# Kernel tuning notes

Measured on AMD Instinct MI355X. Metric: run time of the kernel, lower is better.

Reference implementation:

```python
"""Hybrid bidirectional encoder trunk: DEPTH layers, each = [parallel head-group token mixer] + [conv gated MLP],
sandwich RMSNorm around both sub-layers and adaLN shift/scale/gate from a per-sequence conditioning vector.
Token mixer head groups (all read one normalised input through one combined projection, outputs concatenated
into one output projection):
  A: windowed GQA (|i-j|<=128) with learned per-head sink logit, T5 relative bias, banded blocks
  B: short gated convolution  y = B * dwconv3(C * h)
  C: multi-head latent attention (low-rank q / kv, decoupled rotary key), dense, swept in 128-query blocks
  D: dilated windowed attention, three (window, dilation) head groups, keys gathered by stride, combined
     per position by softmax denominators; T5 relative bias on true distances
Inputs : x (BATCH, SEQ, D_MODEL) f32, c (BATCH, D_MODEL) f32, positions (BATCH, SEQ) int32, per-layer
         parameters stacked on a leading DEPTH axis, one T5 bias table (32, 16) shared by all layers.
Output : (BATCH, SEQ, D_MODEL).
"""
import math
import jax, jax.numpy as jnp
from jax import lax
import numpy as np

D_MODEL = 1024
BATCH = 8
SEQ = 4096
DEPTH = 4

HEAD_DIM = 64
A_Q_HEADS = 4
A_KV_HEADS = 2
A_RADIUS = 128
B_WIDTH = 256
SHORT_CONV = 3
C_HEADS = 4
C_Q_RANK = 256
C_KV_RANK = 128
C_NOPE_DIM = 64
C_ROPE_DIM = 32
C_V_DIM = 64
C_Q_BLOCK = 128
ROPE_THETA = 10000.0
D_HEADS = 4
D_PATTERNS = ((128, 1), (512, 4), (2048, 16))
REL_BUCKETS = 32
REL_MAX_DISTANCE = 1024
N_BIAS_HEADS = A_Q_HEADS + D_HEADS * len(D_PATTERNS)
MIX_WIDTH = A_Q_HEADS * HEAD_DIM + B_WIDTH + C_HEADS * C_V_DIM + D_HEADS * HEAD_DIM
IN_SPLITS = (A_Q_HEADS * HEAD_DIM, A_KV_HEADS * HEAD_DIM, A_KV_HEADS * HEAD_DIM,
             B_WIDTH, B_WIDTH, B_WIDTH,
             C_Q_RANK, C_KV_RANK, C_ROPE_DIM) + (D_HEADS * HEAD_DIM,) * (3 * len(D_PATTERNS))
IN_WIDTH = sum(IN_SPLITS)
D_FF = ((8 * D_MODEL // 3 + 127) // 128) * 128
FFN_CONV = 3
EPS = 1e-6
NEG = -1e30


def rms_norm(x, g):
    x32 = x.astype(jnp.float32)
    y = x32 * lax.rsqrt(jnp.mean(x32 * x32, axis=-1, keepdims=True) + EPS)
    return (y * g.astype(jnp.float32)).astype(x.dtype)


def dwconv3(x, w):
    xp = jnp.pad(x, ((0, 0), (1, 1), (0, 0)))
    return xp[:, :-2] * w[0] + xp[:, 1:-1] * w[1] + xp[:, 2:] * w[2]


def t5_bucket(rel):
    half = REL_BUCKETS // 2
    max_exact = half // 2
    n = jnp.abs(rel)
    n_f = jnp.maximum(n, 1).astype(jnp.float32)
    large = max_exact + (jnp.log(n_f / max_exact) / math.log(REL_MAX_DISTANCE / max_exact)
                         * (half - max_exact)).astype(jnp.int32)
    large = jnp.minimum(large, half - 1)
    return jnp.where(rel > 0, half, 0) + jnp.where(n < max_exact, n, large)


def band_bias(table, radius, stride):
    qi = jnp.arange(radius)[:, None]
    kj = jnp.arange(3 * radius)[None, :]
    rel = (kj - radius - qi) * stride
    return jnp.transpose(table[t5_bucket(rel)], (2, 0, 1))


def banded_attention(q, k, v, bias, sink, return_lse):
    '''Bidirectional windowed attention |i-j| <= R, blocks of R queries against 3R keys.
    q (N, L, H, Dh); k, v (N, L, Hk, Dh); bias (H, R, 3R); sink (H,) or None.
    Returns out (N, L, H, Dh) [, lse (N, L, H) f32].'''
    n, L, H, dh = q.shape
    hk = k.shape[2]
    g = H // hk
    R = bias.shape[1]
    nb = -(-L // R)
    Lp = nb * R
    qb = jnp.pad(q, ((0, 0), (0, Lp - L), (0, 0), (0, 0))).reshape(n, nb, R, hk, g, dh)

    def windows(t):
        tp = jnp.pad(t, ((0, 0), (R, Lp - L + R), (0, 0), (0, 0))).reshape(n, nb + 2, R, hk, dh)
        return jnp.concatenate([tp[:, :-2], tp[:, 1:-1], tp[:, 2:]], axis=2)

    kw, vw = windows(k), windows(v)
    s = jnp.einsum('nbqhgd,nbjhd->nbhgqj', qb, kw, preferred_element_type=jnp.float32) * (dh ** -0.5)
    s = s + bias.astype(jnp.float32).reshape(hk, g, R, 3 * R)
    qpos = jnp.arange(Lp).reshape(nb, R, 1)
    kpos = qpos[:, :1] - R + jnp.arange(3 * R)
    valid = (jnp.abs(kpos - qpos) <= R) & (kpos >= 0) & (kpos < L)
    s = jnp.where(valid[None, :, None, None], s, NEG)
    m = jnp.max(s, axis=-1)
    if sink is not None:
        sk = sink.astype(jnp.float32).reshape(1, 1, hk, g, 1)
        m = jnp.maximum(m, sk)
    p = jnp.exp(s - m[..., None])
    den = jnp.sum(p, axis=-1)
    if sink is not None:
        den = den + jnp.exp(sk - m)
    o = jnp.einsum('nbhgqj,nbjhd->nbqhgd', p, vw.astype(jnp.float32)) / jnp.moveaxis(den, -1, 2)[..., None]
    o = o.reshape(n, Lp, H, dh)[:, :L].astype(q.dtype)
    if not return_lse:
        return o
    lse = jnp.moveaxis(m + jnp.log(den), -1, 2).reshape(n, Lp, H)[:, :L]
    return o, lse


def to_strided(t, d):
    b, s, h, dh = t.shape
    return jnp.swapaxes(t.reshape(b, s // d, d, h, dh), 1, 2).reshape(b * d, s // d, h, dh)


def from_strided(t, batch, d):
    L = t.shape[1]
    rest = t.shape[2:]
    return jnp.swapaxes(t.reshape((batch, d, L) + rest), 1, 2).reshape((batch, L * d) + rest)


def rope(t, cos, sin):
    t1, t2 = jnp.split(t, 2, axis=-1)
    cos = cos.astype(t.dtype)
    sin = sin.astype(t.dtype)
    return jnp.concatenate([t1 * cos - t2 * sin, t2 * cos + t1 * sin], axis=-1)


def mla_attention(q_nope, q_rope, k_nope, k_rope, v):
    b, s, h, _ = q_nope.shape
    nq = s // C_Q_BLOCK
    scale = (C_NOPE_DIM + C_ROPE_DIM) ** -0.5

    def block(args):
        qn, qr = args
        sc = (jnp.einsum('bqhd,bkhd->bhqk', qn, k_nope, preferred_element_type=jnp.float32)
              + jnp.einsum('bqhr,bkr->bhqk', qr, k_rope, preferred_element_type=jnp.float32)) * scale
        p = jax.nn.softmax(sc, axis=-1)
        return jnp.einsum('bhqk,bkhd->bqhd', p.astype(v.dtype), v)

    qn_b = jnp.swapaxes(q_nope.reshape(b, nq, C_Q_BLOCK, h, C_NOPE_DIM), 0, 1)
    qr_b = jnp.swapaxes(q_rope.reshape(b, nq, C_Q_BLOCK, h, C_ROPE_DIM), 0, 1)
    o = lax.map(block, (qn_b, qr_b))
    return jnp.swapaxes(o, 0, 1).reshape(b, s, h * C_V_DIM)


def setup_inputs(seed: int = 0) -> dict:
    key = jax.random.key(seed)
    ks = jax.random.split(key, 18)
    f32 = jnp.float32

    def nrm(k, shape, scale):
        return jax.random.normal(k, shape, f32) * scale

    L = DEPTH
    return {
        'x': nrm(ks[0], (BATCH, SEQ, D_MODEL), 1.0),
        'c': nrm(ks[1], (BATCH, D_MODEL), 1.0),
        'positions': jnp.tile(jnp.arange(SEQ, dtype=jnp.int32)[None, :], (BATCH, 1)),
        'rel_bias': nrm(ks[2], (REL_BUCKETS, N_BIAS_HEADS), 0.5),
        'w_mod': nrm(ks[3], (L, D_MODEL, 6 * D_MODEL), 0.5 * D_MODEL ** -0.5),
        'b_mod': nrm(ks[4], (L, 6 * D_MODEL), 0.01),
        'norm_g': 1.0 + nrm(ks[5], (L, 4, D_MODEL), 0.1),
        'w_in': nrm(ks[6], (L, D_MODEL, IN_WIDTH), D_MODEL ** -0.5),
        'a_sink': nrm(ks[7], (L, A_Q_HEADS), 0.5),
        'b_conv': nrm(ks[8], (L, SHORT_CONV, B_WIDTH), SHORT_CONV ** -0.5),
        'c_norm_q': 1.0 + nrm(ks[9], (L, C_Q_RANK), 0.1),
        'c_norm_kv': 1.0 + nrm(ks[10], (L, C_KV_RANK), 0.1),
        'c_w_uq': nrm(ks[11], (L, C_Q_RANK, C_HEADS * (C_NOPE_DIM + C_ROPE_DIM)), C_Q_RANK ** -0.5),
        'c_w_ukv': nrm(ks[12], (L, C_KV_RANK, C_HEADS * (C_NOPE_DIM + C_V_DIM)), C_KV_RANK ** -0.5),
        'w_out': nrm(ks[13], (L, MIX_WIDTH, D_MODEL), MIX_WIDTH ** -0.5),
        'w_up': nrm(ks[14], (L, D_MODEL, 2 * D_FF), D_MODEL ** -0.5),
        'ffn_conv': nrm(ks[15], (L, FFN_CONV, 2 * D_FF), FFN_CONV ** -0.5),
        'w_down': nrm(ks[16], (L, D_FF, D_MODEL), D_FF ** -0.5),
    }


def reference(x, c, positions, rel_bias, w_mod, b_mod, norm_g, w_in, a_sink, b_conv, c_norm_q, c_norm_kv,
              c_w_uq, c_w_ukv, w_out, w_up, ffn_conv, w_down):
    b, s, _ = x.shape
    bias_a = band_bias(rel_bias[:, :A_Q_HEADS], A_RADIUS, 1)
    bias_d = [band_bias(rel_bias[:, A_Q_HEADS + i * D_HEADS:A_Q_HEADS + (i + 1) * D_HEADS], (w // 2) // d, d)
              for i, (w, d) in enumerate(D_PATTERNS)]
    half = C_ROPE_DIM // 2
    inv_freq = ROPE_THETA ** (-jnp.arange(half, dtype=jnp.float32) / half)
    ang = positions.astype(jnp.float32)[..., None] * inv_freq
    cos, sin = jnp.cos(ang), jnp.sin(ang)
    split_idx = [int(i) for i in np.cumsum(IN_SPLITS)[:-1]]
    c_act = jax.nn.silu(c)

    for l in range(DEPTH):
        mod = (c_act @ w_mod[l] + b_mod[l])[:, None, :]
        sh1, sc1, g1, sh2, sc2, g2 = jnp.split(mod, 6, axis=-1)

        h = rms_norm(x, norm_g[l, 0]) * (1 + sc1) + sh1
        parts = jnp.split(h @ w_in[l], split_idx, axis=-1)
        aq, ak, av, bb, bc, bh, cq, ckv, ckr = parts[:9]
        dqkv = parts[9:]

        oa = banded_attention(aq.reshape(b, s, A_Q_HEADS, HEAD_DIM), ak.reshape(b, s, A_KV_HEADS, HEAD_DIM),
                              av.reshape(b, s, A_KV_HEADS, HEAD_DIM), bias_a, a_sink[l], False).reshape(b, s, -1)

        ob = bb * dwconv3(bc * bh, b_conv[l])

        q = (rms_norm(cq, c_norm_q[l]) @ c_w_uq[l]).reshape(b, s, C_HEADS, C_NOPE_DIM + C_ROPE_DIM)
        kv = (rms_norm(ckv, c_norm_kv[l]) @ c_w_ukv[l]).reshape(b, s, C_HEADS, C_NOPE_DIM + C_V_DIM)
        q_rope = rope(q[..., C_NOPE_DIM:], cos[:, :, None, :], sin[:, :, None, :])
        k_rope = rope(ckr, cos, sin)
        oc = mla_attention(q[..., :C_NOPE_DIM], q_rope, kv[..., :C_NOPE_DIM], k_rope, kv[..., C_NOPE_DIM:])

        outs, lses = [], []
        for i, (w, d) in enumerate(D_PATTERNS):
            qd, kd, vd = (to_strided(t.reshape(b, s, D_HEADS, HEAD_DIM), d) for t in dqkv[3 * i:3 * i + 3])
            o, lse = banded_attention(qd, kd, vd, bias_d[i], None, True)
            outs.append(from_strided(o, b, d))
            lses.append(from_strided(lse, b, d))
        wts = jax.nn.softmax(jnp.stack(lses), axis=0)
        od = jnp.sum(jnp.stack(outs).astype(jnp.float32) * wts[..., None], axis=0).astype(x.dtype).reshape(b, s, -1)

        y = jnp.concatenate([oa, ob, oc, od], axis=-1) @ w_out[l]
        x = x + g1 * rms_norm(y, norm_g[l, 1])

        h = rms_norm(x, norm_g[l, 2]) * (1 + sc2) + sh2
        u = dwconv3(h @ w_up[l], ffn_conv[l])
        ug, uv = jnp.split(u, 2, axis=-1)
        y = (jax.nn.gelu(ug, approximate=True) * uv) @ w_down[l]
        x = x + g2 * rms_norm(y, norm_g[l, 3])
    return x
```

## Files before the change

kernel.hip:

```cpp
#include <hip/hip_runtime.h>
#include <hip/hip_cooperative_groups.h>
#include <cstdio>
#include <cstdint>
namespace cg = cooperative_groups;

#define LAS __attribute__((address_space(3)))
typedef unsigned short bf16_t;
typedef short bf16x8 __attribute__((ext_vector_type(8)));
typedef short s16x4 __attribute__((ext_vector_type(4)));
typedef float f32x4 __attribute__((ext_vector_type(4)));
typedef float f32x2 __attribute__((ext_vector_type(2)));
typedef float f32x16 __attribute__((ext_vector_type(16)));
typedef unsigned u32x4 __attribute__((ext_vector_type(4)));
typedef unsigned u32x2 __attribute__((ext_vector_type(2)));
typedef __bf16 bf16x2_t __attribute__((ext_vector_type(2)));

constexpr int NB = 8, SEQ = 4096, T = NB * SEQ, DM = 1024, NIN = 4096, DFF = 2816, DEPTH = 4;
constexpr int NTHREADS = 512, NWAVES = 8;
constexpr float EPS = 1e-6f, LOG2E = 1.4426950408889634f;
constexpr int PRM = 1280;
constexpr size_t HM_OFF = (size_t)T * PRM;
constexpr int UP0 = 1536, UP1 = 1280, ULD = 3072;

constexpr size_t MiB = 1u << 20;
// ... 595 lines not shown
                const s16x4 hi1 = __builtin_bit_cast(s16x4, __builtin_amdgcn_ds_read_tr16_b64_v4i16((LAS s16x4*)(vp + 8 * BW_VP + 64)));
                o0 = __builtin_amdgcn_mfma_f32_32x32x16_bf16(__builtin_shufflevector(lo0, hi0, 0, 1, 2, 3, 4, 5, 6, 7), xs, o0, 0, 0, 0);
                o1 = __builtin_amdgcn_mfma_f32_32x32x16_bf16(__builtin_shufflevector(lo1, hi1, 0, 1, 2, 3, 4, 5, 6, 7), xs, o1, 0, 0, 0);
            }
    }
#undef BW_LOAD
    {
        int qidx2 = u.q0 + 32 * wid + r; asm volatile("" : "+v"(qidx2));
        const float inv = 1.f / l;
        store_row_t21(u.O + (size_t)qidx2 * u.opitch, o0, o1, inv, h);
        if (u.LSE && h == 0) u.LSE[(size_t)qidx2 * u.lsepitch] = m + __builtin_amdgcn_logf(l);
    }
    __syncthreads();
}

struct Args { const void* in[18]; float* out; unsigned char* ws; };

__device__ __forceinline__ void tr_item(const float* W, int ldw, int k0, int n0, bf16_t* D, int ldd, int drow0, int dk0, LAS float* scr, int lane) {
    if (W) {
        float tv_[32];
#pragma unroll
        for (int i = 0; i < 32; ++i) { const int kk = 2 * i + (lane >> 5); tv_[i] = W[(size_t)(k0 + kk) * ldw + n0 + (lane & 31)]; }
#pragma unroll
        for (int i = 0; i < 32; ++i) { const int kk = 2 * i + (lane >> 5); scr[kk * 33 + (lane & 31)] = tv_[i]; }
    }
    asm volatile("s_waitcnt lgkmcnt(0)" ::: "memory");
    const int c = lane & 7;
#pragma unroll
    for (int j = 0; j < 4; ++j) { const int n = (lane >> 3) + 8 * j; const LAS float* s = scr + (8 * c) * 33 + n;
        unsigned z_ = 0u; asm volatile("" : "+v"(z_)); u32x4 o = {z_, z_, z_, z_};
        if (W) { o.x = pk2(s[0 * 33], s[1 * 33]); o.y = pk2(s[2 * 33], s[3 * 33]); o.z = pk2(s[4 * 33], s[5 * 33]); o.w = pk2(s[6 * 33], s[7 * 33]); }
        *(u32x4*)(D + (size_t)(drow0 + n) * ldd + dk0 + 8 * c) = o; }
    asm volatile("s_waitcnt lgkmcnt(0)" ::: "memory");
}

__device__ __forceinline__ void convert_weights(const float* w_in_, const float* w_uq_, const float* w_ukv_, const float* w_out_, const float* w_up_, const float* w_down_, unsigned char* ws_, int l, LAS unsigned char* lds, int gw, int NGW, int wave, int lane) {
    LAS float* scr = (LAS float*)(lds + wave * 16384);
    unsigned char* ws = ws_;
    const float* w_in = w_in_ + (size_t)l * 1024 * 4000;
    const float* w_uq = w_uq_ + (size_t)l * 256 * 384;
    const float* w_ukv = w_ukv_ + (size_t)l * 128 * 512;
    const float* w_out = w_out_ + (size_t)l * 1024 * 1024;
    const float* w_up = w_up_ + (size_t)l * 1024 * 5632;
    const float* w_down = w_down_ + (size_t)l * 2816 * 1024;
    constexpr int I_IN = 16 * 125, I_OUT = 16 * 32, I_UP = 16 * 176, I_DOWN = 44 * 32, I_MLA = 6 * 32;
    constexpr int NIT = I_IN + I_OUT + I_UP + I_DOWN + I_MLA;
    for (int it = gw; it < NIT; it += NGW) {
        int r = it;
        if (r < I_UP) { const int kb = r / 176, nb = r % 176; const int n0 = 32 * nb;
            int drow; { const int c = n0 < 2816 ? n0 : n0 - 2816; drow = 256 * (c >> 7) + (c & 127) + (n0 < 2816 ? 0 : 128); }
            tr_item(w_up, 5632, 64 * kb, n0, (bf16_t*)(ws + W_UP), 1024, drow, 64 * kb, scr, lane); continue; } r -= I_UP;
        if (r < I_IN) { const int kb = r / 125, nb = r % 125; tr_item(w_in, 4000, 64 * kb, 32 * nb, (bf16_t*)(ws + W_IN), 1024, 32 * nb + (32 * nb >= 1696 ? 96 : 0), 64 * kb, scr, lane); continue; } r -= I_IN;
        if (r < I_DOWN) { const int kb = r / 32, nb = r % 32; tr_item(w_down, 1024, 64 * kb, 32 * nb, (bf16_t*)(ws + W_DOWN), 2816, 32 * nb, 64 * kb, scr, lane); continue; } r -= I_DOWN;
        if (r < I_OUT) { const int kb = r / 32, nb = r % 32; tr_item(w_out, 1024, 64 * kb, 32 * nb, (bf16_t*)(ws + W_OUT), 1024, 32 * nb, 64 * kb, scr, lane); continue; } r -= I_OUT;
        { const int kb = r / 32, nb = r % 32, n0 = 32 * nb; const float* W = nullptr; int ldw = 0, k0 = 0, sn0 = 0;
          if (n0 < 384) { if (kb < 4) { W = w_uq; ldw = 384; k0 = 64 * kb; sn0 = n0; } }
          else if (n0 < 896) { if (kb >= 4) { W = w_ukv; ldw = 512; k0 = 64 * (kb - 4);
                  if (n0 < 640) { const int hk = (n0 - 384) / 64, e0 = (n0 - 384) % 64; sn0 = hk * 128 + e0; } else { const int hv = (n0 - 640) / 64, e0 = (n0 - 640) % 64; sn0 = hv * 128 + 64 + e0; } } }
          tr_item(W, ldw, k0, sn0, (bf16_t*)(ws + W_MLA), 384, n0, 64 * kb, scr, lane); }
    }
}

template <int NR, bool XIN16 = false, bool XOUT16 = false>
__device__ __forceinline__ void row_pass(int row, int rstride, const float* xin, const bf16_t* y, const float* gate, const float* gainY, float* xout,
                                         const float* gainH, const float* sc, const float* sh, bf16_t* hout, int lane) {
    f32x4 xv[NR][4]; f32x4 yv[NR][4];
#pragma unroll
    for (int q = 0; q < NR; ++q) {
        if (XIN16) { const u32x2* xr = (const u32x2*)((const bf16_t*)xin + (size_t)(row + q * rstride) * DM) + lane;
#pragma unroll
            for (int j = 0; j < 4; ++j) xv[q][j] = unpack4(xr[64 * j]); }
        else { const f32x4* xr = (const f32x4*)(xin + (size_t)(row + q * rstride) * DM) + lane;
#pragma unroll
            for (int j = 0; j < 4; ++j) xv[q][j] = xr[64 * j]; } }
    if (y) {
#pragma unroll
        for (int q = 0; q < NR; ++q) { const u32x2* yr = (const u32x2*)(y + (size_t)(row + q * rstride) * DM) + lane;
#pragma unroll
            for (int j = 0; j < 4; ++j) yv[q][j] = unpack4(yr[64 * j]); }
        f32x4 g[4], gy[4];
#pragma unroll
        for (int j = 0; j < 4; ++j) { g[j] = ((const f32x4*)gate)[lane + 64 * j]; gy[j] = ((const f32x4*)gainY)[lane + 64 * j]; }
        float ss[NR];
#pragma unroll
        for (int q = 0; q < NR; ++q) { ss[q] = 0.f;
#pragma unroll
            for (int j = 0; j < 4; ++j) ss[q] += (yv[q][j][0] * yv[q][j][0] + yv[q][j][1] * yv[q][j][1]) + (yv[q][j][2] * yv[q][j][2] + yv[q][j][3] * yv[q][j][3]); }
#pragma unroll
        for (int o = 1; o < 64; o <<= 1) {
#pragma unroll
            for (int q = 0; q < NR; ++q) ss[q] += __shfl_xor(ss[q], o); }
#pragma unroll
        for (int q = 0; q < NR; ++q) { const float rstd = rsqrtf(ss[q] * (1.f / DM) + EPS);
            if (XOUT16) { u32x2* xo = (u32x2*)((bf16_t*)xout + (size_t)(row + q * rstride) * DM) + lane;
#pragma unroll
                for (int j = 0; j < 4; ++j) { xv[q][j] = xv[q][j] + g[j] * (yv[q][j] * rstd * gy[j]); xo[64 * j] = pack4(xv[q][j]); xv[q][j] = unpack4(pack4(xv[q][j])); } }
            else { f32x4* xo = (f32x4*)(xout + (size_t)(row + q * rstride) * DM) + lane;
#pragma unroll
                for (int j = 0; j < 4; ++j) { xv[q][j] = xv[q][j] + g[j] * (yv[q][j] * rstd * gy[j]); xo[64 * j] = xv[q][j]; } } }
    }
    if (hout) {
        f32x4 gh[4], s1[4], s0[4];
#pragma unroll
        for (int j = 0; j < 4; ++j) { gh[j] = ((const f32x4*)gainH)[lane + 64 * j]; s1[j] = ((const f32x4*)sc)[lane + 64 * j]; s0[j] = ((const f32x4*)sh)[lane + 64 * j]; }
        float ss[NR];
#pragma unroll
        for (int q = 0; q < NR; ++q) { ss[q] = 0.f;
#pragma unroll
            for (int j = 0; j < 4; ++j) ss[q] += (xv[q][j][0] * xv[q][j][0] + xv[q][j][1] * xv[q][j][1]) + (xv[q][j][2] * xv[q][j][2] + xv[q][j][3] * xv[q][j][3]); }
#pragma unroll
        for (int o = 1; o < 64; o <<= 1) {
#pragma unroll
            for (int q = 0; q < NR; ++q) ss[q] += __shfl_xor(ss[q], o); }
#pragma unroll
        for (int q = 0; q < NR; ++q) { const float rstd = rsqrtf(ss[q] * (1.f / DM) + EPS);
            u32x2* ho = (u32x2*)(hout + (size_t)(row + q * rstride) * DM) + lane;
#pragma unroll
            for (int j = 0; j < 4; ++j) { const f32x4 hv = (xv[q][j] * rstd * gh[j]) * (1.f + s1[j]) + s0[j]; ho[64 * j] = pack4(hv); } }
    }
}

__device__ __forceinline__ int t5_bucket(int rel) {
    const int n = rel < 0 ? -rel : rel;
    int v;
    if (n < 8) v = n; else { int lg = 8 + (int)(__builtin_amdgcn_logf((float)n * 0.125f) * (8.f / 7.f)); v = lg < 15 ? lg : 15; }
    return (rel > 0 ? 16 : 0) + v;
}


#define XB_TMO      128
#define XB_XCNT(j)  (256  + 64 * (j))
#define XB_XSUB(j)  (1280 + 64 * (j))
#define XB_XGEN(j)  (2304 + 64 * (j))
#define XB_TOP      3328
#define XB_TOPGEN   3392
#define XCD_BAR_WORDS 3456
#define XB_SPIN_CAP (1u << 22)
__device__ __forceinline__ unsigned xb_ld(unsigned* p)              { return __hip_atomic_load(p, __ATOMIC_RELAXED, __HIP_MEMORY_SCOPE_AGENT); }
__device__ __forceinline__ unsigned xb_add(unsigned* p, unsigned v) { return __hip_atomic_fetch_add(p, v, __ATOMIC_RELAXED, __HIP_MEMORY_SCOPE_AGENT); }
__device__ __forceinline__ unsigned xb_xcc_id() { return (unsigned)__builtin_amdgcn_s_getreg((3 << 11) | 20) & 0xFu; }
#define XB_SPIN(cond, bar) do { unsigned _sp = 0; while (cond) { __builtin_amdgcn_s_sleep(1); \
    if ((++_sp & 255u) == 0u) { if (xb_ld(&(bar)[XB_TMO])) break; if (_sp > XB_SPIN_CAP) { atomicAdd(&(bar)[XB_TMO], 1u); break; } } } } while (0)
__device__ __forceinline__ void xcd_barrier_complete(unsigned* bar, unsigned x, unsigned& nloc, unsigned& nx) {
    const unsigned G = gridDim.x;
    unsigned sum, cnt, mine, sp = 0u;
    for (;;) {
        sum = 0u; cnt = 0u; mine = 0u;
#pragma unroll
        for (unsigned j = 0; j < 16; ++j) { const unsigned c = xb_ld(&bar[XB_XCNT(j)]); sum += c; cnt += (c > 0u) ? 1u : 0u; mine = (j == x) ? c : mine; }
        if (sum == G) break;
        __builtin_amdgcn_s_sleep(1);
        if ((++sp & 255u) == 0u) { if (xb_ld(&bar[XB_TMO])) break; if (sp > XB_SPIN_CAP) { atomicAdd(&bar[XB_TMO], 1u); break; } }
    }
    nloc = mine > 0u ? mine : 1u; nx = cnt > 0u ? cnt : 1u;
}
__device__ __forceinline__ void xcd_barrier(unsigned* bar, volatile LAS unsigned* st) {
    asm volatile("s_waitcnt vmcnt(0)" ::: "memory");
    __syncthreads();
    if (threadIdx.x == 0) {
        __builtin_amdgcn_s_waitcnt(0);
        const unsigned x = xb_xcc_id();
        unsigned nloc = st[0], nx = st[1];
        if (nloc == 0u) { xcd_barrier_complete(bar, x, nloc, nx); st[0] = nloc; st[1] = nx; }
        const unsigned old = xb_add(&bar[XB_XSUB(x)], 1u);
        const unsigned gen = old / nloc;
        if (old + 1u == (gen + 1u) * nloc) {
            __builtin_amdgcn_fence(__ATOMIC_RELEASE, "agent");
            asm volatile("s_waitcnt vmcnt(0)" ::: "memory");
            const unsigned og = xb_add(&bar[XB_TOP], 1u);
            const unsigned tg = og / nx;
            if (og + 1u == (tg + 1u) * nx) xb_add(&bar[XB_TOPGEN], 1u);
            else XB_SPIN(xb_ld(&bar[XB_TOPGEN]) == tg, bar);
            __builtin_amdgcn_fence(__ATOMIC_ACQUIRE, "agent");
            xb_add(&bar[XB_XGEN(x)], 1u);
            asm volatile("s_waitcnt vmcnt(0)" ::: "memory");
        } else {
            XB_SPIN(xb_ld(&bar[XB_XGEN(x)]) == gen, bar);
            __builtin_amdgcn_fence(__ATOMIC_ACQUIRE, "agent");
            asm volatile("s_waitcnt vmcnt(0)" ::: "memory");
        }
    }
    __syncthreads();
}
typedef const __attribute__((address_space(4))) Args* CArgsP;
__device__ __forceinline__ CArgsP largs() { CArgsP p = (CArgsP)__builtin_amdgcn_kernarg_segment_ptr(); asm volatile("" : "+s"(p)); return p; }
__device__ __forceinline__ int otid() { int t = threadIdx.x; asm volatile("" : "+v"(t)); return t; }
__global__ void __launch_bounds__(NTHREADS) mega(Args a) {
    extern __shared__ __attribute__((aligned(16))) unsigned char lds_raw[];
    LAS unsigned char* lds = (LAS unsigned char*)lds_raw;
    cg::grid_group grid = cg::this_grid();
    volatile LAS unsigned* bst = (volatile LAS unsigned*)(lds + 131072);
    if (threadIdx.x < 2) bst[threadIdx.x] = 0u;
    __syncthreads();
    if (gridDim.x == 0x7fffffffu) grid.sync();
    { CArgsP ap0 = largs(); unsigned* bar0 = (unsigned*)ap0->ws; if (threadIdx.x == 0) (void)xb_add(&bar0[XB_XCNT(xb_xcc_id())], 1u); }
#define GSYNC() do { CArgsP apb_ = largs(); xcd_barrier((unsigned*)apb_->ws, bst); } while (0)
    const int G = gridDim.x, bid = blockIdx.x;
    const int NGW = G * NWAVES, NGT = G * NTHREADS;
#define PHASE_IDS() const int tid = otid(), lane = tid & 63, wave = __builtin_amdgcn_readfirstlane(tid >> 6); const int gw = bid * NWAVES + wave; const int gt = bid * NTHREADS + tid; (void)gw; (void)gt; (void)lane; PTRS()
#define PTRS() CArgsP ap_ = largs(); unsigned char* ws = ap_->ws; const float* x_in = (const float*)ap_->in[0]; const float* c_in = (const float*)ap_->in[1]; const int* positions = (const int*)ap_->in[2]; const float* rel_bias = (const float*)ap_->in[3]; const float* w_mod = (const float*)ap_->in[4]; const float* b_mod = (const float*)ap_->in[5]; const float* norm_g = (const float*)ap_->in[6]; const float* a_sink = (const float*)ap_->in[8]; const float* b_conv = (const float*)ap_->in[9]; const float* c_norm_q = (const float*)ap_->in[10]; const float* c_norm_kv = (const float*)ap_->in[11]; const float* ffn_conv = (const float*)ap_->in[16]; float* MOD = (float*)(ws + WS_MOD); float* CS = (float*)(ws + WS_CS); float* LUTA = (float*)(ws + WS_LUT); float* LUTD = LUTA + 4 * 257; bf16_t* HB = (bf16_t*)(ws + WS_HB); bf16_t* PROJ = (bf16_t*)(ws + WS_PROJ); bf16_t* UB = (bf16_t*)(ws + WS_PROJ); bf16_t* ACT = (bf16_t*)(ws + WS_ACT); bf16_t* MIX = (bf16_t*)(ws + WS_MIX); bf16_t* DPART = (bf16_t*)(ws + WS_DPART); bf16_t* KR = (bf16_t*)(ws + WS_KR); float* LSEB = (float*)(ws + WS_LSE); float* xout = ap_->out; (void)ws; (void)x_in; (void)c_in; (void)positions; (void)rel_bias; (void)w_mod; (void)b_mod; (void)norm_g; (void)a_sink; (void)b_conv; (void)c_norm_q; (void)c_norm_kv; (void)ffn_conv; (void)MOD; (void)CS; (void)LUTA; (void)LUTD; (void)HB; (void)PROJ; (void)UB; (void)ACT; (void)MIX; (void)DPART; (void)KR; (void)LSEB; (void)xout

    { PHASE_IDS();
    LAS float* sl = (LAS float*)(lds + 65536);
    for (int i = tid; i < 8 * 1024; i += NTHREADS) { const float cv = c_in[i]; sl[i] = cv * __builtin_amdgcn_rcpf(1.f + __builtin_amdgcn_exp2f(-cv * LOG2E)); }
    __syncthreads();
    for (int it = gw; it < DEPTH * 24 * 16; it += NGW) {
        const int l = it / 384, rem = it % 384, cb = rem >> 4, kc = rem & 15;
        const int col = cb * 256 + 4 * lane;
        const float* w = w_mod + ((size_t)l * 1024 + kc * 64) * 6144 + col;
        f32x4 acc[8];
#pragma unroll
        for (int b = 0; b < 8; ++b) acc[b] = (f32x4){0.f, 0.f, 0.f, 0.f};
        for (int k0 = 0; k0 < 64; k0 += 8) {
            f32x4 wv[8];
#pragma unroll
            for (int k = 0; k < 8; ++k) wv[k] = *(const f32x4*)(w + (size_t)(k0 + k) * 6144);
#pragma unroll
            for (int k = 0; k < 8; ++k)
#pragma unroll
                for (int b = 0; b < 8; ++b) acc[b] += wv[k] * sl[b * 1024 + kc * 64 + k0 + k];
        }
        float* MP = (float*)(ws + WS_ACT);
#pragma unroll
        for (int b = 0; b < 8; ++b) *(f32x4*)(MP + (((size_t)l * 16 + kc) * 8 + b) * 6144 + col) = acc[b];
    }
    __syncthreads();
    convert_weights((const float*)ap_->in[7], (const float*)ap_->in[12], (const float*)ap_->in[13], (const float*)ap_->in[14], (const float*)ap_->in[15], (const float*)ap_->in[17], ws, 0, lds, gw, NGW, wave, lane);
    for (int i = gt; i < T * 16; i += NGT) {
        const int row = i >> 4, j = i & 15;
        const float invf = __builtin_amdgcn_exp2f(-(float)j * (13.287712379549449f / 16.f));
        const float ang = (float)positions[row] * invf;
        const double rev = (double)ang * 0.15915494309189535;
        const float fr = (float)(rev - __builtin_rint(rev));
        CS[(size_t)row * 32 + j] = __builtin_amdgcn_cosf(fr);
        CS[(size_t)row * 32 + 16 + j] = __builtin_amdgcn_sinf(fr);
    }
    if (bid == 0) {
        for (int i = tid; i < 4 * 257; i += NTHREADS) { const int hd = i / 257, rel = i % 257 - 128; LUTA[i] = rel_bias[t5_bucket(rel) * 16 + hd] * LOG2E; }
        for (int i = tid; i < 12 * 129; i += NTHREADS) { const int gh = i / 129, ri = i % 129 - 64, g = gh >> 2, hd = gh & 3; const int d = (g == 0) ? 1 : (g == 1 ? 4 : 16);
            LUTD[i] = rel_bias[t5_bucket(ri * d) * 16 + 4 + 4 * g + hd] * LOG2E; }
    }
    }
    GSYNC();
    { PHASE_IDS(); const float* MP = (const float*)(ws + WS_ACT);
      for (int i = gt; i < DEPTH * 8 * 6144; i += NGT) { const int l = i / (8 * 6144), rem = i % (8 * 6144), b = rem / 6144, col = rem % 6144;
          float s = b_mod[l * 6144 + col];
#pragma unroll
          for (int kc = 0; kc < 16; ++kc) s += MP[(((size_t)l * 16 + kc) * 8 + b) * 6144 + col];
          MOD[i] = s; } }
    GSYNC();
    { PHASE_IDS();
    for (int row = 2 * gw; row < T; row += 2 * NGW) {
        const int b = row >> 12; const float* md = MOD + (size_t)b * 6144;
        row_pass<2>(row, 1, x_in, nullptr, nullptr, nullptr, nullptr, norm_g, md + 1024, md, HB, lane);
    } }
    GSYNC();

    for (int l = 0; l < DEPTH; ++l) {
        { PTRS(); pg8::Gemm g{HB, (const bf16_t*)(ws + W_IN), T, NIN, 1024, 1024}; pg8::StaticOrder S; S.init(T, NIN, G, bid);
          pg8::EpiProj E{PROJ}; pg8::gemm_phase<pg8::EpiProj, true>(lds, g, S, E); }
        GSYNC();
        { PHASE_IDS();
        const f32x4 gq = ((const f32x4*)(c_norm_q + l * 256))[lane];
        const f32x2 gk = ((const f32x2*)(c_norm_kv + l * 128))[lane];
        const float* bw = b_conv + (size_t)l * 3 * 256;
        const f32x4 w0 = ((const f32x4*)bw)[lane], w1 = ((const f32x4*)(bw + 256))[lane], w2 = ((const f32x4*)(bw + 512))[lane];
        for (int row0 = 4 * gw; row0 < T; row0 += 4 * NGW) {
            bf16_t* pr = PROJ + (size_t)row0 * PRM;
            const int s0 = row0 & (SEQ - 1);
            u32x2 cqw[4]; unsigned ckw[4]; u32x2 bbw[4]; u32x2 bcw[6], bhw[6];
#pragma unroll
            for (int q = 0; q < 4; ++q) { cqw[q] = ((const u32x2*)(pr + (size_t)q * PRM + 768))[lane]; ckw[q] = ((const unsigned*)(pr + (size_t)q * PRM + 1024))[lane];
                bbw[q] = ((const u32x2*)(pr + (size_t)q * PRM + 0))[lane]; }
#pragma unroll
            for (int k = 0; k < 6; ++k) { const bool ok = (k == 0) ? (s0 > 0) : ((k == 5) ? (s0 + 4 < SEQ) : true);
                bcw[k] = (u32x2){0u, 0u}; bhw[k] = bcw[k];
                if (ok) { bcw[k] = ((const u32x2*)(pr + (ptrdiff_t)(k - 1) * PRM + 256))[lane]; bhw[k] = ((const u32x2*)(pr + (ptrdiff_t)(k - 1) * PRM + 512))[lane]; } }
            const int rq = lane >> 4, ri = lane & 15;
            const float t1 = bf1(pr[(size_t)rq * PRM + 1152 + ri]), t2 = bf1(pr[(size_t)rq * PRM + 1168 + ri]);
            const float cs_ = CS[(size_t)(row0 + rq) * 32 + ri], sn = CS[(size_t)(row0 + rq) * 32 + 16 + ri];
            f32x4 cqv[4]; float kv0[4], kv1[4], ssq[4], ssk[4];
#pragma unroll
            for (int q = 0; q < 4; ++q) { cqv[q] = unpack4(cqw[q]); kv0[q] = bf_lo(ckw[q]); kv1[q] = bf_hi(ckw[q]);
                ssq[q] = (cqv[q][0] * cqv[q][0] + cqv[q][1] * cqv[q][1]) + (cqv[q][2] * cqv[q][2] + cqv[q][3] * cqv[q][3]); ssk[q] = kv0[q] * kv0[q] + kv1[q] * kv1[q]; }
#pragma unroll
            for (int o = 1; o < 64; o <<= 1) {
#pragma unroll
                for (int q = 0; q < 4; ++q) { ssq[q] += __shfl_xor(ssq[q], o); ssk[q] += __shfl_xor(ssk[q], o); } }
#pragma unroll
            for (int q = 0; q < 4; ++q) {
                const float rq_ = rsqrtf(ssq[q] * (1.f / 256.f) + EPS), rk_ = rsqrtf(ssk[q] * (1.f / 128.f) + EPS);
                ((u32x2*)(pr + (size_t)q * PRM + 768))[lane] = pack4(cqv[q] * rq_ * gq);
                ((unsigned*)(pr + (size_t)q * PRM + 1024))[lane] = pk2(kv0[q] * rk_ * gk[0], kv1[q] * rk_ * gk[1]);
            }
            KR[(size_t)(row0 + rq) * 32 + ri] = (bf16_t)(pk2(t1 * cs_ - t2 * sn, 0.f) & 0xffffu);
            KR[(size_t)(row0 + rq) * 32 + 16 + ri] = (bf16_t)(pk2(t2 * cs_ + t1 * sn, 0.f) & 0xffffu);
            f32x4 prod[6];
#pragma unroll
            for (int k = 0; k < 6; ++k) prod[k] = unpack4(bcw[k]) * unpack4(bhw[k]);
#pragma unroll
            for (int q = 0; q < 4; ++q) { const f32x4 ob = unpack4(bbw[q]) * (prod[q] * w0 + prod[q + 1] * w1 + prod[q + 2] * w2);
                ((u32x2*)(MIX + (size_t)(row0 + q) * 1024 + 256))[lane] = pack4(ob); }
        } }
        GSYNC();
        { PTRS(); pg8::Gemm g{PROJ + 768, (const bf16_t*)(ws + W_MLA), T, 1024, 384, PRM}; pg8::StaticOrder S; S.init(T, 1024, G, bid);
          pg8::EpiMla E{HB, 1024, CS, 0.10206207261596575f * LOG2E}; pg8::gemm_phase<pg8::EpiMla, true>(lds, g, S, E); }
        GSYNC();
        { PHASE_IDS();
        if (wave >= 4) __builtin_amdgcn_s_setprio(1);
        for (int ui = bid; ui < 5 * 512; ui += G) {
            const int kind = ui >> 9, idx = ui & 511;
            const int bb = idx >> 6, rem = idx & 63, head = rem >> 4, rr = rem & 15;
            AU u;
            if (kind == 0) {
                const size_t hrow = (size_t)(bb * 4 + head) * SEQ;
                u.Q = HB + hrow * 96; u.qpitch = 96; u.K1 = HB + (size_t)T * 384 + hrow * 64; u.k1pitch = 64; u.K2 = KR + (size_t)bb * SEQ * 32; u.k2pitch = 32;
                u.V = HB + (size_t)T * 640 + hrow * 64; u.vpitch = 64; u.O = MIX + (size_t)bb * SEQ * 1024 + 512 + head * 64; u.opitch = 1024; u.LSE = nullptr; u.lsepitch = 0; u.lut = nullptr;
                u.R = 1 << 20; u.q0 = 256 * rr; u.kt_lo = 0; u.kt_hi = 64; u.sc = 0.10206207261596575f * LOG2E; u.m0 = -1e30f; u.l0 = 0.f;
                attn_unit_c(lds, u, tid, wave, lane);
            } else {
                int Ls;
                if (kind == 1) {
                    const bf16_t* hmb = PROJ + HM_OFF;
                    u.Q = hmb + ((size_t)(bb * 4 + head) * SEQ) * 64; u.qpitch = 64;
                    u.K1 = hmb + (size_t)T * 256 + ((size_t)(bb * 4 + (head >> 1)) * SEQ) * 64; u.k1pitch = 64;
                    u.V = hmb + (size_t)T * 256 + ((size_t)(bb * 4 + 2 + (head >> 1)) * SEQ) * 64; u.vpitch = 64;
                    u.O = MIX + (size_t)bb * SEQ * 1024 + head * 64; u.opitch = 1024; u.LSE = nullptr; u.lsepitch = 0; u.lut = LUTA + head * 257;
                    u.R = 128; u.q0 = 256 * rr; Ls = SEQ; u.m0 = a_sink[l * 4 + head] * LOG2E; u.l0 = 1.f;
                } else {
                    const int g = kind - 2, d = (g == 0) ? 1 : (g == 1 ? 4 : 16);
                    const int res = rr % d, qb = rr / d; Ls = SEQ / d;
                    const size_t brow = (size_t)bb * SEQ + res;
                    { const bf16_t* hmb = PROJ + HM_OFF; const size_t hoff = ((size_t)(bb * 4 + head) * SEQ + (size_t)res * Ls) * 64;
                      u.Q = hmb + (size_t)(2 + 3 * g) * T * 256 + hoff; u.K1 = hmb + (size_t)(3 + 3 * g) * T * 256 + hoff; u.V = hmb + (size_t)(4 + 3 * g) * T * 256 + hoff;
                      u.qpitch = 64; u.k1pitch = 64; u.vpitch = 64; }
                    u.O = DPART + (size_t)g * T * 256 + brow * 256 + head * 64; u.opitch = d * 256; u.LSE = LSEB + (size_t)g * T * 4 + brow * 4 + head; u.lsepitch = 4 * d;
                    u.lut = LUTD + (g * 4 + head) * 129; u.R = 64; u.q0 = 256 * qb; u.m0 = -1e30f; u.l0 = 0.f;
                }
                u.K2 = nullptr; u.k2pitch = 0; u.sc = 0.125f * LOG2E;
                const int lo = (u.q0 - u.R) >> 6, hi = ((u.q0 + 255 + u.R) >> 6) + 1;
                u.kt_lo = lo < 0 ? 0 : lo; u.kt_hi = hi > (Ls >> 6) ? (Ls >> 6) : hi;
                attn_unit_w(lds, u, tid, wave, lane);
            }
        }
        __builtin_amdgcn_s_setprio(0); }
        GSYNC();
        { PHASE_IDS();
        const int hd = lane >> 4;
        for (int row0 = 4 * gw; row0 < T; row0 += 4 * NGW) {
            float lse[4][3]; u32x2 dv[4][3];
#pragma unroll
            for (int q = 0; q < 4; ++q)
#pragma unroll
                for (int g = 0; g < 3; ++g) { lse[q][g] = LSEB[(size_t)g * T * 4 + (size_t)(row0 + q) * 4 + hd]; dv[q][g] = ((const u32x2*)(DPART + (size_t)g * T * 256 + (size_t)(row0 + q) * 256))[lane]; }
#pragma unroll
            for (int q = 0; q < 4; ++q) {
                const float mx = fmaxf(lse[q][0], fmaxf(lse[q][1], lse[q][2]));
                const float e0 = __builtin_amdgcn_exp2f(lse[q][0] - mx), e1 = __builtin_amdgcn_exp2f(lse[q][1] - mx), e2 = __builtin_amdgcn_exp2f(lse[q][2] - mx);
                const float inv = 1.f / (e0 + e1 + e2);
                const f32x4 od = (unpack4(dv[q][0]) * e0 + unpack4(dv[q][1]) * e1 + unpack4(dv[q][2]) * e2) * inv;
                ((u32x2*)(MIX + (size_t)(row0 + q) * 1024 + 768))[lane] = pack4(od);
            }
        } }
        GSYNC();
        { PTRS(); pg8::Gemm g{MIX, (const bf16_t*)(ws + W_OUT), T, 1024, 1024, 1024}; pg8::StaticOrder S; S.init(T, 1024, G, bid);
          pg8::EpiBf16 E{HB, 1024}; pg8::gemm_phase<pg8::EpiBf16, true>(lds, g, S, E); }
        GSYNC();
        { PHASE_IDS(); const float* MODl = MOD + (size_t)l * 8 * 6144; const float* ng = norm_g + (size_t)l * 4 * 1024;
        for (int row = 4 * gw; row < T; row += 4 * NGW) {
            const int b = row >> 12; const float* md = MODl + (size_t)b * 6144;
            if (l == 0) row_pass<4, false, true>(row, 1, x_in, HB, md + 2048, ng + 1024, (float*)(ws + WS_PROJ + 16 * MiB), ng + 2048, md + 4096, md + 3072, HB, lane);
            else row_pass<4, true, true>(row, 1, (const float*)((const bf16_t*)xout + (size_t)T * DM), HB, md + 2048, ng + 1024, (float*)(ws + WS_PROJ + 16 * MiB), ng + 2048, md + 4096, md + 3072, HB, lane);
        } }
        GSYNC();
        { PTRS(); pg8::Gemm g{HB, (const bf16_t*)(ws + W_UP), T, 2 * DFF, 1024, 1024}; pg8::StaticOrder S; S.init(T, 2 * DFF, G, bid);
          pg8::EpiConv E{ACT, (float*)(ws + WS_PROJ), ffn_conv + (size_t)l * 3 * 5632}; pg8::gemm_phase<pg8::EpiConv, true>(lds, g, S, E); }
        GSYNC();
        { PHASE_IDS();
          pg8::StaticOrder S; S.init(T, 1024, G, bid); pg8::Unit uu;
          const float* UH = (const float*)(ws + WS_PROJ);
          const float* fw = ffn_conv + (size_t)l * 3 * 5632;
          for (int i = 0; S.next(i, uu); ++i) {
              const int pm = uu.pm;
              if (tid < 352) {
                  const int c = 8 * tid, tile = c >> 7, within = c & 127, gcol = 256 * tile + within;
                  float wg[3][8], wv[3][8];
#pragma unroll
                  for (int t3 = 0; t3 < 3; ++t3) { const f32x4 a0 = *(const f32x4*)(fw + t3 * 5632 + c), a1 = *(const f32x4*)(fw + t3 * 5632 + c + 4);
                      const f32x4 b0 = *(const f32x4*)(fw + t3 * 5632 + 2816 + c), b1 = *(const f32x4*)(fw + t3 * 5632 + 2816 + c + 4);
#pragma unroll
                      for (int e = 0; e < 4; ++e) { wg[t3][e] = a0[e]; wg[t3][4 + e] = a1[e]; wv[t3][e] = b0[e]; wv[t3][4 + e] = b1[e]; } }
#pragma unroll
                  for (int which = 0; which < 2; ++which) {
                      const int row = 256 * pm + (which ? 255 : 0), s = row & (SEQ - 1);
                      const float* up_p = which ? UH + ((size_t)pm * 4 + 2) * 5632 : UH + ((size_t)(pm - 1) * 4 + 3) * 5632;
                      const bool up_ok = which ? true : (s != 0);
                      const float* cur_p = UH + ((size_t)pm * 4 + (which ? 3 : 0)) * 5632;
                      const float* dn_p = which ? UH + ((size_t)(pm + 1) * 4) * 5632 : UH + ((size_t)pm * 4 + 1) * 5632;
                      const bool dn_ok = which ? (s != SEQ - 1) : true;
                      float ug[8], uv[8];
#pragma unroll
                      for (int hf = 0; hf < 2; ++hf) {
                          const f32x4 z = {0.f, 0.f, 0.f, 0.f};
                          const f32x4 gu = up_ok ? *(const f32x4*)(up_p + gcol + 4 * hf) : z, vu = up_ok ? *(const f32x4*)(up_p + gcol + 128 + 4 * hf) : z;
                          const f32x4 gc = *(const f32x4*)(cur_p + gcol + 4 * hf), vc = *(const f32x4*)(cur_p + gcol + 128 + 4 * hf);
                          const f32x4 gd = dn_ok ? *(const f32x4*)(dn_p + gcol + 4 * hf) : z, vd = dn_ok ? *(const f32x4*)(dn_p + gcol + 128 + 4 * hf) : z;
#pragma unroll
                          for (int e = 0; e < 4; ++e) { const int k = 4 * hf + e;
                              ug[k] = wg[0][k] * gu[e] + wg[1][k] * gc[e] + wg[2][k] * gd[e];
                              uv[k] = wv[0][k] * vu[e] + wv[1][k] * vc[e] + wv[2][k] * vd[e]; }
                      }
                      u32x4 ow;
#pragma unroll
                      for (int e2 = 0; e2 < 4; ++e2) ow[e2] = pk2(gelu_tanh(ug[2 * e2]) * uv[2 * e2], gelu_tanh(ug[2 * e2 + 1]) * uv[2 * e2 + 1]);
                      *(u32x4*)(ACT + (size_t)row * DFF + c) = ow;
                  }
              }
          }
          asm volatile("s_waitcnt vmcnt(0)" ::: "memory"); __syncthreads();
        }
        { PTRS(); pg8::Gemm g{ACT, (const bf16_t*)(ws + W_DOWN), T, 1024, DFF, DFF}; pg8::StaticOrder S; S.init(T, 1024, G, bid);
          pg8::EpiBf16 E{HB, 1024}; pg8::gemm_phase<pg8::EpiBf16, true>(lds, g, S, E); }
        GSYNC();
        { PHASE_IDS(); const float* MODl = MOD + (size_t)l * 8 * 6144; const float* ng = norm_g + (size_t)l * 4 * 1024;
            const bool lastl = (l == DEPTH - 1);
            const float* MODn = MOD + (size_t)(lastl ? l : l + 1) * 8 * 6144;
            const float* ngn = norm_g + (size_t)(lastl ? l : l + 1) * 4 * 1024;
            for (int row = 4 * gw; row < T; row += 4 * NGW) {
                const int b = row >> 12; const float* md = MODl + (size_t)b * 6144; const float* mdn = MODn + (size_t)b * 6144;
                if (lastl) row_pass<4, true, false>(row, 1, (const float*)(ws + WS_PROJ + 16 * MiB), HB, md + 5120, ng + 3072, xout, ngn, mdn + 1024, mdn, nullptr, lane);
                else row_pass<4, true, true>(row, 1, (const float*)(ws + WS_PROJ + 16 * MiB), HB, md + 5120, ng + 3072, (float*)((bf16_t*)xout + (size_t)T * DM), ngn, mdn + 1024, mdn, HB, lane);
            }
            if (!lastl) convert_weights((const float*)ap_->in[7], (const float*)ap_->in[12], (const float*)ap_->in[13], (const float*)ap_->in[14], (const float*)ap_->in[15], (const float*)ap_->in[17], ws, l + 1, lds, gw, NGW, wave, lane);
        }
        if (l + 1 < DEPTH) GSYNC();
    }
}

extern "C" void kernel_launch(void* const* d_in, const int* in_sizes, int n_in, void* d_out, int out_size, void* d_ws, size_t ws_size, hipStream_t stream) {
    static int grid = 0;
    if (grid == 0) {
        if (n_in != 18 || ws_size < WS_END) { fprintf(stderr, "kernel_launch: unexpected n_in %d / ws_size %zu (need %zu)\n", n_in, ws_size, (size_t)WS_END); grid = -1; return; }
        int dev = 0, cus = 0;
        hipGetDevice(&dev); hipDeviceGetAttribute(&cus, hipDeviceAttributeMultiprocessorCount, dev);
        if (hipFuncSetAttribute((const void*)mega, hipFuncAttributeMaxDynamicSharedMemorySize, LDS_BYTES) != hipSuccess) { fprintf(stderr, "hipFuncSetAttribute failed\n"); grid = -1; return; }
        grid = cus > 0 ? cus : 256;
    }
    if (grid < 0) return;
    hipMemsetAsync(d_ws, 0, XCD_BAR_WORDS * 4, stream);
    Args a{};
    for (int i = 0; i < 18; ++i) a.in[i] = d_in[i];
    a.out = (float*)d_out; a.ws = (unsigned char*)d_ws;
    void* args[] = {&a};
    hipError_t e = hipLaunchCooperativeKernel((const void*)mega, dim3(grid), dim3(NTHREADS), args, LDS_BYTES, stream);
    if (e != hipSuccess) fprintf(stderr, "cooperative launch failed: %s (grid %d)\n", hipGetErrorString(e), grid);
}
```

Baseline: 5.866 ms.

## Reorder MLA projection after windowed attention and fuse MLA attention with D-combine phase

Moves the MLA up-projection GEMM so it runs after the windowed/dilated attention phase, which no longer waits on it, removing one grid sync. The MLA dense attention units then run in the same phase as the dilated-attention combine, with no barrier between them, so the two workloads can overlap. The total number of grid-wide syncs drops by one. The risk is load imbalance, since blocks doing the combine pass and blocks doing MLA units now share a phase. There is also a possible read hazard on HB if another phase reuses that buffer.

Measured after the change: 5.814 ms. About the same (-0.9%).

```diff
diff --git a/kernel.hip b/kernel.hip
--- a/kernel.hip
+++ b/kernel.hip
@@ -921,13 +921,9 @@
             for (int q = 0; q < 4; ++q) { const f32x4 ob = unpack4(bbw[q]) * (prod[q] * w0 + prod[q + 1] * w1 + prod[q + 2] * w2);
                 ((u32x2*)(MIX + (size_t)(row0 + q) * 1024 + 256))[lane] = pack4(ob); }
         } }
-        GSYNC();
-        { PTRS(); pg8::Gemm g{PROJ + 768, (const bf16_t*)(ws + W_MLA), T, 1024, 384, PRM}; pg8::StaticOrder S; S.init(T, 1024, G, bid);
-          pg8::EpiMla E{HB, 1024, CS, 0.10206207261596575f * LOG2E}; pg8::gemm_phase<pg8::EpiMla, true>(lds, g, S, E); }
-        GSYNC();
         { PHASE_IDS();
         if (wave >= 4) __builtin_amdgcn_s_setprio(1);
-        for (int ui = bid; ui < 5 * 512; ui += G) {
+        for (int ui = 512 + bid; ui < 5 * 512; ui += G) {
             const int kind = ui >> 9, idx = ui & 511;
             const int bb = idx >> 6, rem = idx & 63, head = rem >> 4, rr = rem & 15;
             AU u;
@@ -964,6 +960,9 @@
         }
         __builtin_amdgcn_s_setprio(0); }
         GSYNC();
+        { PTRS(); pg8::Gemm g{PROJ + 768, (const bf16_t*)(ws + W_MLA), T, 1024, 384, PRM}; pg8::StaticOrder S; S.init(T, 1024, G, bid);
+          pg8::EpiMla E{HB, 1024, CS, 0.10206207261596575f * LOG2E}; pg8::gemm_phase<pg8::EpiMla, true>(lds, g, S, E); }
+        GSYNC();
         { PHASE_IDS();
         const int hd = lane >> 4;
         for (int row0 = 4 * gw; row0 < T; row0 += 4 * NGW) {
@@ -981,6 +980,44 @@
                 ((u32x2*)(MIX + (size_t)(row0 + q) * 1024 + 768))[lane] = pack4(od);
             }
         } }
+        { PHASE_IDS();
+        if (wave >= 4) __builtin_amdgcn_s_setprio(1);
+        for (int ui = bid; ui < 512; ui += G) {
+            const int kind = ui >> 9, idx = ui & 511;
+            const int bb = idx >> 6, rem = idx & 63, head = rem >> 4, rr = rem & 15;
+            AU u;
+            if (kind == 0) {
+                const size_t hrow = (size_t)(bb * 4 + head) * SEQ;
+                u.Q = HB + hrow * 96; u.qpitch = 96; u.K1 = HB + (size_t)T * 384 + hrow * 64; u.k1pitch = 64; u.K2 = KR + (size_t)bb * SEQ * 32; u.k2pitch = 32;
+                u.V = HB + (size_t)T * 640 + hrow * 64; u.vpitch = 64; u.O = MIX + (size_t)bb * SEQ * 1024 + 512 + head * 64; u.opitch = 1024; u.LSE = nullptr; u.lsepitch = 0; u.lut = nullptr;
+                u.R = 1 << 20; u.q0 = 256 * rr; u.kt_lo = 0; u.kt_hi = 64; u.sc = 0.10206207261596575f * LOG2E; u.m0 = -1e30f; u.l0 = 0.f;
+                attn_unit_c(lds, u, tid, wave, lane);
+            } else {
+                int Ls;
+                if (kind == 1) {
+                    const bf16_t* hmb = PROJ + HM_OFF;
+                    u.Q = hmb + ((size_t)(bb * 4 + head) * SEQ) * 64; u.qpitch = 64;
+                    u.K1 = hmb + (size_t)T * 256 + ((size_t)(bb * 4 + (head >> 1)) * SEQ) * 64; u.k1pitch = 64;
+                    u.V = hmb + (size_t)T * 256 + ((size_t)(bb * 4 + 2 + (head >> 1)) * SEQ) * 64; u.vpitch = 64;
+                    u.O = MIX + (size_t)bb * SEQ * 1024 + head * 64; u.opitch = 1024; u.LSE = nullptr; u.lsepitch = 0; u.lut = LUTA + head * 257;
+                    u.R = 128; u.q0 = 256 * rr; Ls = SEQ; u.m0 = a_sink[l * 4 + head] * LOG2E; u.l0 = 1.f;
+                } else {
+                    const int g = kind - 2, d = (g == 0) ? 1 : (g == 1 ? 4 : 16);
+                    const int res = rr % d, qb = rr / d; Ls = SEQ / d;
+                    const size_t brow = (size_t)bb * SEQ + res;
+                    { const bf16_t* hmb = PROJ + HM_OFF; const size_t hoff = ((size_t)(bb * 4 + head) * SEQ + (size_t)res * Ls) * 64;
+                      u.Q = hmb + (size_t)(2 + 3 * g) * T * 256 + hoff; u.K1 = hmb + (size_t)(3 + 3 * g) * T * 256 + hoff; u.V = hmb + (size_t)(4 + 3 * g) * T * 256 + hoff;
+                      u.qpitch = 64; u.k1pitch = 64; u.vpitch = 64; }
+                    u.O = DPART + (size_t)g * T * 256 + brow * 256 + head * 64; u.opitch = d * 256; u.LSE = LSEB + (size_t)g * T * 4 + brow * 4 + head; u.lsepitch = 4 * d;
+                    u.lut = LUTD + (g * 4 + head) * 129; u.R = 64; u.q0 = 256 * qb; u.m0 = -1e30f; u.l0 = 0.f;
+                }
+                u.K2 = nullptr; u.k2pitch = 0; u.sc = 0.125f * LOG2E;
+                const int lo = (u.q0 - u.R) >> 6, hi = ((u.q0 + 255 + u.R) >> 6) + 1;
+                u.kt_lo = lo < 0 ? 0 : lo; u.kt_hi = hi > (Ls >> 6) ? (Ls >> 6) : hi;
+                attn_unit_w(lds, u, tid, wave, lane);
+            }
+        }
+        __builtin_amdgcn_s_setprio(0); }
         GSYNC();
         { PTRS(); pg8::Gemm g{MIX, (const bf16_t*)(ws + W_OUT), T, 1024, 1024, 1024}; pg8::StaticOrder S; S.init(T, 1024, G, bid);
           pg8::EpiBf16 E{HB, 1024}; pg8::gemm_phase<pg8::EpiBf16, true>(lds, g, S, E); }
```
